# Optimization experiments

Measured on AMD Instinct MI355X. Metric: run time of the kernel, lower is better.

## Reference

```python
"""One inference step of a 2-layer hybrid streaming encoder (chunk-causal, CHUNK = 64 frames).

Per layer (pre-RMSNorm before each sub-layer, plain residual adds):
  x += 1/2 * SwiGLU_1(rms(x))                                   (macaron half-step)
  h  = rms(x); z = h @ W_in + b_in   (one combined projection, columns split into
       q | k | v | B | C | h_conv | gate_attn | gate_conv)
  a  = sliding-window (128, whole chunks) GQA with per-head attention sinks, NoPE
  c  = B * dwconv3_causal(C * h_conv)                           (short gated conv)
  x += W_o( sigmoid(gate_attn) * (a @ W_oa) + sigmoid(gate_conv) * (c @ W_oc) )
  x += 1/2 * SwiGLU_2(rms(x))                                   (macaron half-step)
Final RMSNorm.

Chunk-causal attention: a query in chunk c reads every key in chunks c-2, c-1, c.

Inputs:
  x_prompt   (BATCH, SEQ, D_MODEL)        first SEQ frames of new streams (positions 0..SEQ-1)
  x_sample   (DEC_BATCH, DEC_SEQ, D_MODEL) next frames (positions PAST_LEN..PAST_LEN+DEC_SEQ-1)
  cache_k, cache_v (DEPTH, DEC_BATCH, WIN_KEEP, N_KV_HEADS, HEAD_DIM), WIN_KEEP = min(WINDOW, PAST_LEN):
             K/V rows of positions PAST_LEN-WIN_KEEP..PAST_LEN-1
  state_conv (DEPTH, DEC_BATCH, CONV_WIDTH-1, D_CONV): last conv-input rows (C * h_conv)
  followed by the weights (stacked over DEPTH).
Returns the tuple
  (y_prompt      (BATCH, SEQ, D_MODEL),
   y_sample      (DEC_BATCH, DEC_SEQ, D_MODEL),
   new_k_prompt  (DEPTH, BATCH, WIN_KEEP, N_KV_HEADS, HEAD_DIM),
   new_v_prompt  (DEPTH, BATCH, WIN_KEEP, N_KV_HEADS, HEAD_DIM),
   new_conv_prompt (DEPTH, BATCH, CONV_WIDTH-1, D_CONV),
   new_k_sample  (DEPTH, DEC_BATCH, WIN_KEEP, N_KV_HEADS, HEAD_DIM),
   new_v_sample  (DEPTH, DEC_BATCH, WIN_KEEP, N_KV_HEADS, HEAD_DIM),
   new_conv_sample (DEPTH, DEC_BATCH, CONV_WIDTH-1, D_CONV))
"""
import jax, jax.numpy as jnp
from jax import lax

D_MODEL = 1024
BATCH = 8
SEQ = 8192
DEPTH = 2
DEC_BATCH = 16
DEC_SEQ = 32
PAST_LEN = 1024

CHUNK = 64
N_HEADS = 16
N_KV_HEADS = 2
HEAD_DIM = 64
GROUP = N_HEADS // N_KV_HEADS
Q_DIM = N_HEADS * HEAD_DIM
KV_DIM = N_KV_HEADS * HEAD_DIM
WINDOW = 128
WIN_CHUNKS = WINDOW // CHUNK
SPAN = (WIN_CHUNKS + 1) * CHUNK
D_CONV = D_MODEL
CONV_WIDTH = 3
D_FF = 2816
EPS = 1e-6
ATTN_SCALE = HEAD_DIM ** -0.5
SPLITS = (Q_DIM, KV_DIM, KV_DIM, D_CONV, D_CONV, D_CONV, D_MODEL, D_MODEL)
N_IN = sum(SPLITS)
SPLIT_AT = tuple(sum(SPLITS[:i + 1]) for i in range(len(SPLITS) - 1))


def rms_norm(x, g):
    xf = x.astype(jnp.float32)
    y = xf * lax.rsqrt(jnp.mean(xf * xf, axis=-1, keepdims=True) + EPS)
    return (y * g.astype(jnp.float32)).astype(x.dtype)


def half_ffn(x, g, w_gate, w_up, w_down):
    h = rms_norm(x, g)
    return x + 0.5 * ((jax.nn.silu(h @ w_gate) * (h @ w_up)) @ w_down)


def mixer_inputs(x, g, w_in, b_in):
    h = rms_norm(x, g)
    return jnp.split(h @ w_in + b_in, SPLIT_AT, axis=-1)


def sink_softmax(s, sink):
    m = jnp.maximum(jnp.max(s, axis=-1, keepdims=True), sink)
    e = jnp.exp(s - m)
    return e / (jnp.sum(e, axis=-1, keepdims=True) + jnp.exp(sink - m))


def banded_sink_attention(q, k, v, sinks):
    b, n = q.shape[:2]
    nc = n // CHUNK
    qc = q.reshape(b, nc, CHUNK, N_KV_HEADS, GROUP, HEAD_DIM)

    def windows(t):
        tp = jnp.pad(t.reshape(b, n, N_KV_HEADS, HEAD_DIM),
                     ((0, 0), (WIN_CHUNKS * CHUNK, 0), (0, 0), (0, 0)))
        tp = tp.reshape(b, nc + WIN_CHUNKS, CHUNK, N_KV_HEADS, HEAD_DIM)
        return jnp.concatenate([tp[:, i:i + nc] for i in range(WIN_CHUNKS + 1)], axis=2)

    kw, vw = windows(k), windows(v)
    s = jnp.einsum('bcqhgd,bcjhd->bchgqj', qc, kw,
                   preferred_element_type=jnp.float32) * ATTN_SCALE
    key_chunk = jnp.arange(nc)[:, None] - WIN_CHUNKS + jnp.arange(SPAN)[None, :] // CHUNK
    s = jnp.where((key_chunk >= 0)[None, :, None, None, None, :], s, -jnp.inf)
    sink = sinks.astype(jnp.float32).reshape(1, 1, N_KV_HEADS, GROUP, 1, 1)
    p = sink_softmax(s, sink).astype(vw.dtype)
    o = jnp.einsum('bchgqj,bcjhd->bcqhgd', p, vw)
    return o.reshape(b, n, Q_DIM)


def sample_sink_attention(q, k_all, v_all, sinks):
    b, n = q.shape[:2]
    qs = q.reshape(b, n, N_KV_HEADS, GROUP, HEAD_DIM)
    s = jnp.einsum('bqhgd,bjhd->bhgqj', qs, k_all,
                   preferred_element_type=jnp.float32) * ATTN_SCALE
    sink = sinks.astype(jnp.float32).reshape(1, N_KV_HEADS, GROUP, 1, 1)
    p = sink_softmax(s, sink).astype(v_all.dtype)
    o = jnp.einsum('bhgqj,bjhd->bqhgd', p, v_all)
    return o.reshape(b, n, Q_DIM)


def causal_dwconv(up, w, n):
    out = up[:, 0:n] * w[0]
    for j in range(1, CONV_WIDTH):
        out = out + up[:, j:j + n] * w[j]
    return out


def merge_branches(attn, conv, g_attn, g_conv, w_o_attn, w_o_conv, w_o):
    m = jax.nn.sigmoid(g_attn) * (attn @ w_o_attn) + jax.nn.sigmoid(g_conv) * (conv @ w_o_conv)
    return m @ w_o


def setup_inputs(seed: int = 0) -> dict:
    key = jax.random.key(seed)
    ks = jax.random.split(key, 24)

    def nrm(k, shape, scale):
        return jax.random.normal(k, shape, jnp.float32) * scale

    win_keep = min(WINDOW, PAST_LEN)
    return {
        "x_prompt": nrm(ks[0], (BATCH, SEQ, D_MODEL), 1.0),
        "x_sample": nrm(ks[1], (DEC_BATCH, DEC_SEQ, D_MODEL), 1.0),
        "cache_k": nrm(ks[2], (DEPTH, DEC_BATCH, win_keep, N_KV_HEADS, HEAD_DIM), 1.0),
        "cache_v": nrm(ks[3], (DEPTH, DEC_BATCH, win_keep, N_KV_HEADS, HEAD_DIM), 1.0),
        "state_conv": nrm(ks[4], (DEPTH, DEC_BATCH, CONV_WIDTH - 1, D_CONV), 1.0),
        "norm_ffn1": 1.0 + nrm(ks[5], (DEPTH, D_MODEL), 0.05),
        "w1_gate": nrm(ks[6], (DEPTH, D_MODEL, D_FF), D_MODEL ** -0.5),
        "w1_up": nrm(ks[7], (DEPTH, D_MODEL, D_FF), D_MODEL ** -0.5),
        "w1_down": nrm(ks[8], (DEPTH, D_FF, D_MODEL), D_FF ** -0.5),
        "norm_mix": 1.0 + nrm(ks[9], (DEPTH, D_MODEL), 0.05),
        "w_in": nrm(ks[10], (DEPTH, D_MODEL, N_IN), D_MODEL ** -0.5),
        "b_in": nrm(ks[11], (DEPTH, N_IN), 0.02),
        "sinks": nrm(ks[12], (DEPTH, N_HEADS), 0.5),
        "conv_w": nrm(ks[13], (DEPTH, CONV_WIDTH, D_CONV), CONV_WIDTH ** -0.5),
        "w_o_attn": nrm(ks[14], (DEPTH, Q_DIM, D_MODEL), Q_DIM ** -0.5),
        "w_o_conv": nrm(ks[15], (DEPTH, D_CONV, D_MODEL), D_CONV ** -0.5),
        "w_o": nrm(ks[16], (DEPTH, D_MODEL, D_MODEL), D_MODEL ** -0.5),
        "norm_ffn2": 1.0 + nrm(ks[17], (DEPTH, D_MODEL), 0.05),
        "w2_gate": nrm(ks[18], (DEPTH, D_MODEL, D_FF), D_MODEL ** -0.5),
        "w2_up": nrm(ks[19], (DEPTH, D_MODEL, D_FF), D_MODEL ** -0.5),
        "w2_down": nrm(ks[20], (DEPTH, D_FF, D_MODEL), D_FF ** -0.5),
        "norm_final": 1.0 + nrm(ks[21], (D_MODEL,), 0.05),
    }


def reference(x_prompt, x_sample, cache_k, cache_v, state_conv,
              norm_ffn1, w1_gate, w1_up, w1_down,
              norm_mix, w_in, b_in, sinks, conv_w, w_o_attn, w_o_conv, w_o,
              norm_ffn2, w2_gate, w2_up, w2_down, norm_final):
    xp, xs = x_prompt, x_sample
    n_p, n_s = xp.shape[1], xs.shape[1]
    keep_s = cache_k.shape[2]
    keep_p = min(WINDOW, n_p)
    kp_l, vp_l, cp_l, ks_l, vs_l, cs_l = [], [], [], [], [], []
    for l in range(DEPTH):
        xp = half_ffn(xp, norm_ffn1[l], w1_gate[l], w1_up[l], w1_down[l])
        xs = half_ffn(xs, norm_ffn1[l], w1_gate[l], w1_up[l], w1_down[l])

        q, k, v, b_gate, c_gate, h_conv, g_attn, g_conv = mixer_inputs(xp, norm_mix[l], w_in[l], b_in[l])
        attn = banded_sink_attention(q, k, v, sinks[l])
        u = c_gate * h_conv
        up = jnp.pad(u, ((0, 0), (CONV_WIDTH - 1, 0), (0, 0)))
        conv = b_gate * causal_dwconv(up, conv_w[l], n_p)
        xp = xp + merge_branches(attn, conv, g_attn, g_conv, w_o_attn[l], w_o_conv[l], w_o[l])
        bp = xp.shape[0]
        kp_l.append(k[:, n_p - keep_p:].reshape(bp, keep_p, N_KV_HEADS, HEAD_DIM))
        vp_l.append(v[:, n_p - keep_p:].reshape(bp, keep_p, N_KV_HEADS, HEAD_DIM))
        cp_l.append(u[:, n_p - (CONV_WIDTH - 1):])

        q, k, v, b_gate, c_gate, h_conv, g_attn, g_conv = mixer_inputs(xs, norm_mix[l], w_in[l], b_in[l])
        bs = xs.shape[0]
        k_all = jnp.concatenate([cache_k[l], k.reshape(bs, n_s, N_KV_HEADS, HEAD_DIM)], axis=1)
        v_all = jnp.concatenate([cache_v[l], v.reshape(bs, n_s, N_KV_HEADS, HEAD_DIM)], axis=1)
        attn = sample_sink_attention(q, k_all, v_all, sinks[l])
        u = c_gate * h_conv
        up = jnp.concatenate([state_conv[l], u], axis=1)
        conv = b_gate * causal_dwconv(up, conv_w[l], n_s)
        xs = xs + merge_branches(attn, conv, g_attn, g_conv, w_o_attn[l], w_o_conv[l], w_o[l])
        ks_l.append(k_all[:, -keep_s:])
        vs_l.append(v_all[:, -keep_s:])
        cs_l.append(up[:, -(CONV_WIDTH - 1):])

        xp = half_ffn(xp, norm_ffn2[l], w2_gate[l], w2_up[l], w2_down[l])
        xs = half_ffn(xs, norm_ffn2[l], w2_gate[l], w2_up[l], w2_down[l])

    y_prompt = rms_norm(xp, norm_final)
    y_sample = rms_norm(xs, norm_final)
    return (y_prompt, y_sample, jnp.stack(kp_l), jnp.stack(vp_l), jnp.stack(cp_l),
            jnp.stack(ks_l), jnp.stack(vs_l), jnp.stack(cs_l))
```

## Files before the change

kernel.hip:

```cpp
#include <hip/hip_runtime.h>
#include <hip/hip_cooperative_groups.h>
#include <cstdio>
#include <cstdint>
namespace cg = cooperative_groups;

constexpr int DM = 1024, DFF = 2816, NIN = 6400;
constexpr int NB = 8, SEQ = 8192, SBAT = 16, SSEQ = 32;
constexpr int MP = NB * SEQ, MS = SBAT * SSEQ, MT = MP + MS;
constexpr float EPS = 1e-6f, LOG2E = 1.4426950408889634f;
constexpr float QSCALE = 0.125f * LOG2E;

typedef float f32x2_t __attribute__((ext_vector_type(2)));
typedef __bf16 bf16x2_t __attribute__((ext_vector_type(2)));
__device__ __forceinline__ unsigned cvtpk(float lo, float hi) { f32x2_t v = {lo, hi}; bf16x2_t b = __builtin_convertvector(v, bf16x2_t); return __builtin_bit_cast(unsigned, b); }
__device__ __forceinline__ float bflo(unsigned w) { return __uint_as_float(w << 16); }
__device__ __forceinline__ float bfhi(unsigned w) { return __uint_as_float(w & 0xffff0000u); }
__device__ __forceinline__ float fast_sigmoid(float z) { return __builtin_amdgcn_rcpf(1.0f + __builtin_amdgcn_exp2f(-z * LOG2E)); }

namespace pg8 {
#define PG8_LAS __attribute__((address_space(3)))
typedef unsigned short bf16_t;
typedef short bf16x8 __attribute__((ext_vector_type(8)));
typedef float f32x4 __attribute__((ext_vector_type(4)));
typedef unsigned u32x4 __attribute__((ext_vector_type(4)));
// ... 7 lines not shown
struct Gemm { const bf16_t* A; const bf16_t* Bt; int M, N, K; };

struct StaticOrder {
    int nM, nN, nwg, G, c;
    __host__ __device__ void init(int M, int N, int G_, int c_) { nM = M / BM; nN = N / BM; nwg = nM * nN; G = G_; c = c_; }
    __host__ __device__ bool next(int i, Unit& u) const {
        const long L = (long)i * G + c; if (L >= nwg) return false;
        int wgid = (int)L; { const int q = nwg / NXCD, r = nwg % NXCD, xcd = wgid % NXCD, off = wgid / NXCD; wgid = (xcd < r ? xcd * (q + 1) : r * (q + 1) + (xcd - r) * q) + off; }
        const int nig = WGM * nN, gid = wgid / nig, fm = gid * WGM, gsz = (nM - fm) < WGM ? (nM - fm) : WGM;
        u.pm = fm + ((wgid % nig) % gsz); u.pn = (wgid % nig) / gsz; return true;
    }
    __device__ __forceinline__ void a_ready(const Unit&) const {}
    __device__ __forceinline__ void done(const Unit&) const {}
};

__device__ __forceinline__ float row_rs(const float* ss, int row) { return __builtin_amdgcn_rsqf(ss[row] * (1.0f / 1024.0f) + EPS); }

struct EpiSwiGLU {
    static constexpr bool PERM = true, AFTER_DRAIN = false;
    bf16_t* H; const float* ss;
    __device__ __forceinline__ void operator()(const f32x4 (&acc)[2][2][4][2], const Unit& u, int wr, int wc, int fr, int fq) const {
        const int row0 = u.pm * BM + wr * 64 + fr, col0 = u.pn * 128 + wc * 32 + 8 * fq;
#pragma unroll
        for (int ai = 0; ai < 2; ++ai)
#pragma unroll
            for (int m = 0; m < 4; ++m) {
                const int row = row0 + ai * HALF + m * 16; const float rs = row_rs(ss, row);
                float h[8];
#pragma unroll
                for (int n = 0; n < 2; ++n)
#pragma unroll
                    for (int e = 0; e < 4; ++e) { const float g = acc[ai][0][m][n][e] * rs, up = acc[ai][1][m][n][e] * rs; h[n * 4 + e] = g * fast_sigmoid(g) * up; }
                u32x4 w; w.x = cvtpk(h[0], h[1]); w.y = cvtpk(h[2], h[3]); w.z = cvtpk(h[4], h[5]); w.w = cvtpk(h[6], h[7]);
                *(u32x4*)(H + (size_t)row * DFF + col0) = w;
            }
    }
};

struct EpiResid {
    static constexpr bool PERM = true, AFTER_DRAIN = false;
    const float* baseP; const float* baseS; float* out; bf16_t* xb; float* ssn; float scale;
    __device__ __forceinline__ void operator()(const f32x4 (&acc)[2][2][4][2], const Unit& u, int wr, int wc, int fr, int fq) const {
        const int row0 = u.pm * BM + wr * 64 + fr, col0 = u.pn * BM + wc * 32 + 8 * fq;
#pragma unroll
        for (int ai = 0; ai < 2; ++ai)
#pragma unroll
            for (int m = 0; m < 4; ++m) {
                const int row = row0 + ai * HALF + m * 16;
                const float* b = (row < MP) ? baseP + (size_t)row * DM : baseS + (size_t)(row - MP) * DM;
                float sq = 0.f;
#pragma unroll
                for (int bj = 0; bj < 2; ++bj) {
                    const int c = col0 + bj * HALF;
                    const f32x4 b0 = *(const f32x4*)(b + c), b1 = *(const f32x4*)(b + c + 4);
                    const f32x4 o0 = b0 + acc[ai][bj][m][0] * scale, o1 = b1 + acc[ai][bj][m][1] * scale;
                    *(f32x4*)(out + (size_t)row * DM + c) = o0; *(f32x4*)(out + (size_t)row * DM + c + 4) = o1;
                    u32x4 w; w.x = cvtpk(o0[0], o0[1]); w.y = cvtpk(o0[2], o0[3]); w.z = cvtpk(o1[0], o1[1]); w.w = cvtpk(o1[2], o1[3]);
                    *(u32x4*)(xb + (size_t)row * DM + c) = w;
                    sq += (o0[0] * o0[0] + o0[1] * o0[1]) + (o0[2] * o0[2] + o0[3] * o0[3]) + (o1[0] * o1[0] + o1[1] * o1[1]) + (o1[2] * o1[2] + o1[3] * o1[3]);
                }
                sq += __shfl_xor(sq, 16); sq += __shfl_xor(sq, 32);
                if (fq == 0) unsafeAtomicAdd(ssn + row, sq);
            }
    }
};

struct EpiMixIn {
    static constexpr bool PERM = true, AFTER_DRAIN = false;
    const float* ss; const float* bias; bf16_t *Q, *KV, *BG, *U, *SA, *SC;
    __device__ __forceinline__ void operator()(const f32x4 (&acc)[2][2][4][2], const Unit& u, int wr, int wc, int fr, int fq) const {
        const int pn = u.pn; bf16_t* dst; int ld, cbase, mode; float sc = 1.f;
        if (pn < 4) { dst = Q; ld = DM; cbase = pn * 256; mode = 0; sc = QSCALE; }
        else if (pn == 4) { dst = KV; ld = 256; cbase = 0; mode = 0; }
        else if (pn < 9) { dst = BG; ld = DM; cbase = (pn - 5) * 256; mode = 0; }
        else if (pn < 17) { dst = U; ld = DM; cbase = (pn - 9) * 128; mode = 2; }
        else if (pn < 21) { dst = SA; ld = DM; cbase = (pn - 17) * 256; mode = 1; }
        else { dst = SC; ld = DM; cbase = (pn - 21) * 256; mode = 1; }
// ... 175 lines not shown
#undef PG8_WAIT_L
#undef PG8_BAR
#undef PG8_SCHED
}
}

#define GAS __attribute__((address_space(1)))
#define LAS __attribute__((address_space(3)))
typedef unsigned short bf16;
typedef float f32x4 __attribute__((ext_vector_type(4)));
typedef float f32x16 __attribute__((ext_vector_type(16)));
typedef unsigned u32x4 __attribute__((ext_vector_type(4)));
typedef short bf16x8 __attribute__((ext_vector_type(8)));
typedef short s16x4 __attribute__((ext_vector_type(4)));
constexpr size_t MiB = 1u << 20;
constexpr size_t WS_SS = 0;
constexpr size_t WS_BIAS = 3 * MiB;
constexpr size_t WS_W = 4 * MiB;
constexpr size_t E_W1GU = 0, E_W1D = E_W1GU + (size_t)2 * DFF * DM, E_WIN = E_W1D + (size_t)DM * DFF, E_WOA = E_WIN + (size_t)NIN * DM, E_WOC = E_WOA + (size_t)DM * DM,
                 E_WO = E_WOC + (size_t)DM * DM, E_W2GU = E_WO + (size_t)DM * DM, E_W2D = E_W2GU + (size_t)2 * DFF * DM, E_LAYER = E_W2D + (size_t)DM * DFF;
constexpr size_t WS_XB = 116 * MiB;
constexpr size_t ACT = (size_t)MT * DM * 2;
constexpr size_t WS_Q = 246 * MiB, WS_BG = WS_Q + ACT, WS_U = WS_BG + ACT, WS_SA = WS_U + ACT, WS_SC = WS_SA + ACT, WS_KV = WS_SC + ACT, WS_END = WS_KV + (size_t)MT * 256 * 2;
constexpr size_t WS_H = WS_Q;
static_assert(WS_W + 2 * E_LAYER * 2 <= WS_XB && WS_XB + ACT <= WS_Q && WS_H + (size_t)MT * DFF * 2 <= WS_SA && WS_END <= (size_t)1024 * MiB, "d_ws map");
constexpr size_t O_YP = 0, O_YS = (size_t)MP * DM, O_KP = O_YS + (size_t)MS * DM, O_VP = O_KP + 2 * 8 * 128 * 128, O_CP = O_VP + 2 * 8 * 128 * 128, O_KS = O_CP + 2 * 8 * 2 * 1024,
                 O_VS = O_KS + 2 * 16 * 128 * 128, O_CS = O_VS + 2 * 16 * 128 * 128, O_END = O_CS + 2 * 16 * 2 * 1024;

#ifndef MK_SKIP
#define MK_SKIP 0
#endif
constexpr int NWAVES = 8, NTHR = 512;
constexpr int LDS_BYTES = 135168;

struct Args {
    const float* x_prompt; const float* x_sample; const float* cache_k; const float* cache_v; const float* state_conv;
    const float* norm_ffn1; const float* w1_gate; const float* w1_up; const float* w1_down;
    const float* norm_mix; const float* w_in; const float* b_in; const float* sinks; const float* conv_w; const float* w_o_attn; const float* w_o_conv; const float* w_o;
    const float* norm_ffn2; const float* w2_gate; const float* w2_up; const float* w2_down; const float* norm_final;
    float* out; unsigned char* ws;
};

__device__ __forceinline__ float wave_sum(float v) {
#pragma unroll
    for (int o = 1; o < 64; o <<= 1) v += __shfl_xor(v, o);
// ... 31 lines not shown
            transpose_item((up ? a.w1_up : a.w1_gate) + (size_t)l * DM * DFF, DM, DFF, a.norm_ffn1 + l * DM, Wl + E_W1GU, gu_map(nb * 32, up), scr, kb * 64, nb * 32, lane); continue; } r -= 2 * I_G;
        if (r < I_D) { const int kb = r / 32, nb = r % 32; transpose_item(a.w1_down + (size_t)l * DFF * DM, DFF, DM, nullptr, Wl + E_W1D, nb * 32, scr, kb * 64, nb * 32, lane); continue; } r -= I_D;
        if (r < I_IN) { const int kb = r / 200, nb = r % 200; transpose_item(a.w_in + (size_t)l * DM * NIN, DM, NIN, a.norm_mix + l * DM, Wl + E_WIN, win_map(nb * 32), scr, kb * 64, nb * 32, lane); continue; } r -= I_IN;
        if (r < 3 * I_O) { const int w = r / I_O; r -= w * I_O; const int kb = r / 32, nb = r % 32; const float* src = (w == 0 ? a.w_o_attn : w == 1 ? a.w_o_conv : a.w_o) + (size_t)l * DM * DM;
            transpose_item(src, DM, DM, nullptr, Wl + (w == 0 ? E_WOA : w == 1 ? E_WOC : E_WO), nb * 32, scr, kb * 64, nb * 32, lane); continue; } r -= 3 * I_O;
        if (r < 2 * I_G) { const int up = r >= I_G; if (up) r -= I_G; const int kb = r / 88, nb = r % 88;
            transpose_item((up ? a.w2_up : a.w2_gate) + (size_t)l * DM * DFF, DM, DFF, a.norm_ffn2 + l * DM, Wl + E_W2GU, gu_map(nb * 32, up), scr, kb * 64, nb * 32, lane); continue; } r -= 2 * I_G;
        { const int kb = r / 32, nb = r % 32; transpose_item(a.w2_down + (size_t)l * DFF * DM, DFF, DM, nullptr, Wl + E_W2D, nb * 32, scr, kb * 64, nb * 32, lane); }
    }
    float* ss = (float*)(a.ws + WS_SS); bf16* XB = (bf16*)(a.ws + WS_XB);
    for (int m = gw; m < MT; m += NGW) {
        const float* xr = (m < MP) ? a.x_prompt + (size_t)m * DM : a.x_sample + (size_t)(m - MP) * DM;
        f32x4 v[4]; float s = 0.f;
#pragma unroll
        for (int j = 0; j < 4; ++j) { v[j] = ((const f32x4*)xr)[lane + 64 * j]; s += (v[j].x * v[j].x + v[j].y * v[j].y) + (v[j].z * v[j].z + v[j].w * v[j].w); }
        s = wave_sum(s); if (lane == 0) ss[m] = s;
        unsigned long long* o8 = (unsigned long long*)(XB + (size_t)m * DM) + lane;
#pragma unroll
        for (int j = 0; j < 4; ++j) o8[64 * j] = (unsigned long long)cvtpk(v[j].x, v[j].y) | ((unsigned long long)cvtpk(v[j].z, v[j].w) << 32);
    }
    const int gt = blockIdx.x * NTHR + tid, NGT = gridDim.x * NTHR;
    for (int i = gt; i < 6 * MT; i += NGT) ss[MT + i] = 0.f;
    float* bp = (float*)(a.ws + WS_BIAS);
    for (int i = gt; i < 2 * NIN; i += NGT) { const int l = i / NIN, n = i - l * NIN; bp[l * NIN + win_map(n)] = a.b_in[i]; }
}

constexpr int KS_STRIDE = 144, VT_STRIDE = 408;
constexpr int LDS_KS = 0, LDS_VT = 192 * KS_STRIDE, LDS_WSF = LDS_VT + 64 * VT_STRIDE, ATT_LDS = LDS_WSF + NWAVES * 32 * 4;
constexpr int N_ATT_ITEMS = 32 + NB * 128 * 2;
__device__ __forceinline__ int crow(int r, int hi) { return (r & 3) + 8 * (r >> 2) + 4 * hi; }

__device__ __forceinline__ void attn_item(LAS unsigned char* lds, bf16* QO, const bf16* KV, const float* ck, const float* cv, const float* sinks, int item, int tid, int lane, int wave) {
    int qrow0, nqb, blo, bhi, h, sb = 0; long kvrow0 = 0; bool sample;
    if (item < 32) { sample = true; sb = item >> 1; h = item & 1; qrow0 = MP + sb * 32; nqb = 1; blo = 0; bhi = 5; }
    else { sample = false; const int it = item - 32; h = it & 1; const int c = (it >> 1) & 127, b = it >> 8; qrow0 = b * SEQ + c * 64; nqb = 2; blo = c >= 2 ? 0 : 2 * (2 - c); bhi = 6; kvrow0 = (long)b * SEQ + (long)(c - 2) * 64; }
    for (int ch = tid; ch < 1536; ch += NTHR) {
        const int j = ch >> 3, dg = ch & 7, blk = j >> 5;
        if (blk >= blo && blk < bhi) {
            u32x4 kx, vx;
            if (sample && j < 128) {
                const size_t o = ((size_t)(sb * 128 + j)) * 128 + h * 64 + dg * 8;
                const f32x4 k0 = *(const f32x4*)(ck + o), k1 = *(const f32x4*)(ck + o + 4), v0 = *(const f32x4*)(cv + o), v1 = *(const f32x4*)(cv + o + 4);
                kx.x = cvtpk(k0[0], k0[1]); kx.y = cvtpk(k0[2], k0[3]); kx.z = cvtpk(k1[0], k1[1]); kx.w = cvtpk(k1[2], k1[3]);
                vx.x = cvtpk(v0[0], v0[1]); vx.y = cvtpk(v0[2], v0[3]); vx.z = cvtpk(v1[0], v1[1]); vx.w = cvtpk(v1[2], v1[3]);
            } else {
                const long row = sample ? (long)(MP + sb * 32 + (j - 128)) : kvrow0 + j;
                const bf16* p = KV + (size_t)row * 256 + h * 64 + dg * 8;
                kx = *(const u32x4*)p; vx = *(const u32x4*)(p + 128);
            }
            *(LAS u32x4*)(lds + LDS_KS + j * KS_STRIDE + dg * 16) = kx;
            LAS unsigned short* vt = (LAS unsigned short*)(lds + LDS_VT + (dg * 8) * VT_STRIDE + j * 2);
            vt[0 * (VT_STRIDE / 2)] = (unsigned short)(vx.x & 0xffffu); vt[1 * (VT_STRIDE / 2)] = (unsigned short)(vx.x >> 16);
            vt[2 * (VT_STRIDE / 2)] = (unsigned short)(vx.y & 0xffffu); vt[3 * (VT_STRIDE / 2)] = (unsigned short)(vx.y >> 16);
            vt[4 * (VT_STRIDE / 2)] = (unsigned short)(vx.z & 0xffffu); vt[5 * (VT_STRIDE / 2)] = (unsigned short)(vx.z >> 16);
            vt[6 * (VT_STRIDE / 2)] = (unsigned short)(vx.w & 0xffffu); vt[7 * (VT_STRIDE / 2)] = (unsigned short)(vx.w >> 16);
        }
    }
    __syncthreads();
    const int r32 = lane & 31, hi = lane >> 5, head = h * 8 + wave;
    const float sink2 = sinks[head] * LOG2E;
    LAS float* wsf = (LAS float*)(lds + LDS_WSF) + wave * 32;
    for (int qb = 0; qb < nqb; ++qb) {
        bf16* qp = QO + (size_t)(qrow0 + qb * 32 + r32) * DM + head * 64 + hi * 8;
        bf16x8 qf[4];
#pragma unroll
        for (int d0 = 0; d0 < 4; ++d0) qf[d0] = *(const bf16x8*)(qp + d0 * 16);
        f32x16 s[6];
#pragma unroll
        for (int kvb = 0; kvb < 6; ++kvb) {
            if (kvb >= blo && kvb < bhi) {
                f32x16 acc;
#pragma unroll
                for (int i = 0; i < 16; ++i) acc[i] = 0.f;
#pragma unroll
                for (int d0 = 0; d0 < 4; ++d0) { const bf16x8 kf = *(const LAS bf16x8*)(lds + LDS_KS + (kvb * 32 + r32) * KS_STRIDE + d0 * 32 + hi * 16);
                    acc = __builtin_amdgcn_mfma_f32_32x32x16_bf16(kf, qf[d0], acc, 0, 0, 0); }
                s[kvb] = acc;
            } else {
// ... 25 lines not shown
                    u32x4 pw; pw.x = cvtpk(s[kvb][8 * st + 0], s[kvb][8 * st + 1]); pw.y = cvtpk(s[kvb][8 * st + 2], s[kvb][8 * st + 3]);
                    pw.z = cvtpk(s[kvb][8 * st + 4], s[kvb][8 * st + 5]); pw.w = cvtpk(s[kvb][8 * st + 6], s[kvb][8 * st + 7]);
                    const bf16x8 pf = __builtin_bit_cast(bf16x8, pw);
#pragma unroll
                    for (int db = 0; db < 2; ++db) {
                        const LAS unsigned char* vp = lds + LDS_VT + (db * 32 + r32) * VT_STRIDE + (kvb * 32 + 16 * st + 4 * hi) * 2;
                        const s16x4 lo = *(const LAS s16x4*)vp, hh = *(const LAS s16x4*)(vp + 16);
                        const bf16x8 vf = __builtin_shufflevector(lo, hh, 0, 1, 2, 3, 4, 5, 6, 7);
                        o[db] = __builtin_amdgcn_mfma_f32_32x32x16_bf16(pf, vf, o[db], 0, 0, 0);
                    }
                }
            }
        }
        if (hi == 0) wsf[r32] = l;
        LDS_WAIT(); __builtin_amdgcn_wave_barrier(); asm volatile("" ::: "memory");
        bf16* op = QO + (size_t)(qrow0 + qb * 32) * DM + head * 64 + r32;
#pragma unroll
        for (int i = 0; i < 16; ++i) {
            const int q = crow(i, hi); const float rl = __builtin_amdgcn_rcpf(wsf[q]);
            const unsigned w0 = cvtpk(o[0][i] * rl, o[1][i] * rl);
            op[(size_t)q * DM] = (unsigned short)(w0 & 0xffffu); op[(size_t)q * DM + 32] = (unsigned short)(w0 >> 16);
        }
        LDS_WAIT(); __builtin_amdgcn_wave_barrier(); asm volatile("" ::: "memory");
    }
    __syncthreads();
}

__device__ __forceinline__ void conv_chunk(bf16* BG, const bf16* U, const float* cw, const float* st  , int chunk, int tid) {
    const int cgp = tid & 127, rsub = tid >> 7, c0 = cgp * 8;
    const int t0 = chunk * 16 + rsub * 4;
    float w[3][8];
// ... 41 lines not shown
        int r = i;
        if (r < 2 * N_KP) { const int v = r >= N_KP; if (v) r -= N_KP; const int e = r * 4, hd = e & 127, j = (e >> 7) & 127, b = e >> 14;
            *(f32x4*)(out + (v ? O_VP : O_KP) + (size_t)l * 8 * 128 * 128 + e) = bf4(KV + (size_t)(b * SEQ + SEQ - 128 + j) * 256 + v * 128 + hd); continue; } r -= 2 * N_KP;
        if (r < N_CP) { const int e = r * 4, c = e & 1023, ii = (e >> 10) & 1, b = e >> 11;
            *(f32x4*)(out + O_CP + (size_t)l * 8 * 2 * 1024 + e) = bf4(U + (size_t)(b * SEQ + SEQ - 2 + ii) * DM + c); continue; } r -= N_CP;
        if (r < 2 * N_KS) { const int v = r >= N_KS; if (v) r -= N_KS; const int e = r * 4, hd = e & 127, j = (e >> 7) & 127, b = e >> 14;
            f32x4 val;
            if (j < 96) val = *(const f32x4*)((v ? a.cache_v : a.cache_k) + ((size_t)(l * 16 + b) * 128 + 32 + j) * 128 + hd);
            else val = bf4(KV + (size_t)(MP + b * SSEQ + j - 96) * 256 + v * 128 + hd);
            *(f32x4*)(out + (v ? O_VS : O_KS) + (size_t)l * 16 * 128 * 128 + e) = val; continue; } r -= 2 * N_KS;
        { const int e = r * 4, c = e & 1023, ii = (e >> 10) & 1, b = e >> 11;
            *(f32x4*)(out + O_CS + (size_t)l * 16 * 2 * 1024 + e) = bf4(U + (size_t)(MP + b * SSEQ + SSEQ - 2 + ii) * DM + c); }
    }
}

__device__ __forceinline__ int opaque_tid() { int t = threadIdx.x; asm volatile("" : "+v"(t)); return t; }
__global__ void __launch_bounds__(NTHR, 2) fwd_megakernel(Args a) {
    extern __shared__ __attribute__((aligned(16))) unsigned char lds_raw[];
    LAS unsigned char* lds = (LAS unsigned char*)lds_raw;
    cg::grid_group grid = cg::this_grid();
    const int G = gridDim.x, bx = blockIdx.x;
    unsigned char* ws = a.ws;
    float* ss = (float*)(ws + WS_SS);
    bf16* XB = (bf16*)(ws + WS_XB); bf16* H = (bf16*)(ws + WS_H);
    bf16 *Q = (bf16*)(ws + WS_Q), *BG = (bf16*)(ws + WS_BG), *U = (bf16*)(ws + WS_U), *SA = (bf16*)(ws + WS_SA), *SC = (bf16*)(ws + WS_SC), *KV = (bf16*)(ws + WS_KV);
    float* xout = a.out;

#if !(MK_SKIP & 1)
    { const int tid = opaque_tid(), lane = tid & 63, wave = __builtin_amdgcn_readfirstlane(tid >> 6); prologue(a, lds, tid, lane, wave); }
#endif
    grid.sync();

#pragma nounroll
    for (int l = 0; l < 2; ++l) {
        const bf16* Wl = (const bf16*)(ws + WS_W) + (size_t)l * E_LAYER;
#if !(MK_SKIP & 2)
        { pg8::Gemm g{XB, Wl + E_W1GU, MT, 2 * DFF, DM}; pg8::StaticOrder S; S.init(MT, 2 * DFF, G, bx); pg8::EpiSwiGLU E{H, ss + (size_t)(3 * l) * MT};
          pg8::gemm_phase<pg8::EpiSwiGLU, pg8::StaticOrder, true, true>(lds, g, S, E); }
#endif
        grid.sync();
#if !(MK_SKIP & 4)
        { pg8::Gemm g{H, Wl + E_W1D, MT, DM, DFF}; pg8::StaticOrder S; S.init(MT, DM, G, bx);
          pg8::EpiResid E{l == 0 ? a.x_prompt : xout, l == 0 ? a.x_sample : xout + (size_t)MP * DM, xout, XB, ss + (size_t)(3 * l + 1) * MT, 0.5f};
          pg8::gemm_phase<pg8::EpiResid, pg8::StaticOrder, true, true>(lds, g, S, E); }
#endif
        grid.sync();
#if !(MK_SKIP & 8)
        { pg8::Gemm g{XB, Wl + E_WIN, MT, NIN, DM}; pg8::StaticOrder S; S.init(MT, NIN, G, bx);
          pg8::EpiMixIn E{ss + (size_t)(3 * l + 1) * MT, (const float*)(ws + WS_BIAS) + l * NIN, Q, KV, BG, U, SA, SC};
          pg8::gemm_phase<pg8::EpiMixIn, pg8::StaticOrder, true, true>(lds, g, S, E); }
#endif
        grid.sync();
#if !(MK_SKIP & 16)
        { const int tid = opaque_tid(), lane = tid & 63, wave = __builtin_amdgcn_readfirstlane(tid >> 6);
          const float* ck = a.cache_k + (size_t)l * 16 * 128 * 128; const float* cv = a.cache_v + (size_t)l * 16 * 128 * 128;
          for (int it = bx; it < N_ATT_ITEMS; it += G) attn_item(lds, Q, KV, ck, cv, a.sinks + l * 16, it, tid, lane, wave);
          for (int ch = bx; ch < MT / 16; ch += G) conv_chunk(BG, U, a.conv_w + (size_t)l * 3 * DM, a.state_conv + (size_t)l * 16 * 2 * DM, ch, tid);
          state_copies(a, l, KV, U, bx * NTHR + tid, G * NTHR); }
#endif
        grid.sync();
#if !(MK_SKIP & 32)
        { pg8::Gemm g{Q, Wl + E_WOA, MT, DM, DM}; pg8::StaticOrder S; S.init(MT, DM, G, bx); pg8::EpiGate E{SA, nullptr};
          pg8::gemm_phase<pg8::EpiGate, pg8::StaticOrder, true, true>(lds, g, S, E); }
        { pg8::Gemm g{BG, Wl + E_WOC, MT, DM, DM}; pg8::StaticOrder S; S.init(MT, DM, G, bx); pg8::EpiGate E{SC, SA};
          pg8::gemm_phase<pg8::EpiGate, pg8::StaticOrder, true, true>(lds, g, S, E); }
#endif
        grid.sync();
#if !(MK_SKIP & 64)
        { pg8::Gemm g{SC, Wl + E_WO, MT, DM, DM}; pg8::StaticOrder S; S.init(MT, DM, G, bx);
          pg8::EpiResid E{xout, xout + (size_t)MP * DM, xout, XB, ss + (size_t)(3 * l + 2) * MT, 1.0f};
          pg8::gemm_phase<pg8::EpiResid, pg8::StaticOrder, true, true>(lds, g, S, E); }
#endif
        grid.sync();
#if !(MK_SKIP & 128)
        { pg8::Gemm g{XB, Wl + E_W2GU, MT, 2 * DFF, DM}; pg8::StaticOrder S; S.init(MT, 2 * DFF, G, bx); pg8::EpiSwiGLU E{H, ss + (size_t)(3 * l + 2) * MT};
          pg8::gemm_phase<pg8::EpiSwiGLU, pg8::StaticOrder, true, true>(lds, g, S, E); }
#endif
        grid.sync();
#if !(MK_SKIP & 256)
        { pg8::Gemm g{H, Wl + E_W2D, MT, DM, DFF}; pg8::StaticOrder S; S.init(MT, DM, G, bx);
          pg8::EpiResid E{xout, xout + (size_t)MP * DM, xout, XB, ss + (size_t)(3 * l + 3) * MT, 0.5f};
          pg8::gemm_phase<pg8::EpiResid, pg8::StaticOrder, true, true>(lds, g, S, E); }
#endif
        grid.sync();
    }
    { const int tid = opaque_tid(), lane = tid & 63, wave = __builtin_amdgcn_readfirstlane(tid >> 6);
      const int gw = bx * NWAVES + wave, NGW = G * NWAVES; const float* ssf = ss + (size_t)6 * MT;
      f32x4 gv[4];
#pragma unroll
      for (int j = 0; j < 4; ++j) gv[j] = ((const f32x4*)a.norm_final)[lane + 64 * j];
      for (int m = gw; m < MT; m += NGW) { const float rs = __builtin_amdgcn_rsqf(ssf[m] * (1.0f / 1024.0f) + EPS); f32x4* xr = (f32x4*)(xout + (size_t)m * DM);
#pragma unroll
          for (int j = 0; j < 4; ++j) { const f32x4 v = xr[lane + 64 * j]; xr[lane + 64 * j] = v * rs * gv[j]; } } }
}

extern "C" void kernel_launch(void* const* d_in, const int* in_sizes, int n_in, void* d_out, int out_size, void* d_ws, size_t ws_size, hipStream_t stream) {
    static int grid = 0;
    if (grid == 0) {
        if (n_in != 22 || in_sizes[0] != MP * DM || (size_t)out_size != O_END || ws_size < WS_END) { fprintf(stderr, "kernel_launch: unexpected shapes (n_in %d, in0 %d, out %d, ws %zu)\n", n_in, n_in > 0 ? in_sizes[0] : -1, out_size, ws_size); grid = -1; return; }
        int dev = 0, cus = 0, per_cu = 0;
        hipGetDevice(&dev); hipDeviceGetAttribute(&cus, hipDeviceAttributeMultiprocessorCount, dev);
        if (hipFuncSetAttribute((const void*)fwd_megakernel, hipFuncAttributeMaxDynamicSharedMemorySize, LDS_BYTES) != hipSuccess) { fprintf(stderr, "kernel_launch: hipFuncSetAttribute failed\n"); grid = -1; return; }
        if (hipOccupancyMaxActiveBlocksPerMultiprocessor(&per_cu, (const void*)fwd_megakernel, NTHR, LDS_BYTES) != hipSuccess || per_cu < 1) { fprintf(stderr, "kernel_launch: occupancy query says %d\n", per_cu); per_cu = 1; }
        (void)hipGetLastError();
        grid = cus;
    }
    if (grid < 0) return;
    Args a{};
    a.x_prompt = (const float*)d_in[0]; a.x_sample = (const float*)d_in[1]; a.cache_k = (const float*)d_in[2]; a.cache_v = (const float*)d_in[3]; a.state_conv = (const float*)d_in[4];
    a.norm_ffn1 = (const float*)d_in[5]; a.w1_gate = (const float*)d_in[6]; a.w1_up = (const float*)d_in[7]; a.w1_down = (const float*)d_in[8];
    a.norm_mix = (const float*)d_in[9]; a.w_in = (const float*)d_in[10]; a.b_in = (const float*)d_in[11]; a.sinks = (const float*)d_in[12]; a.conv_w = (const float*)d_in[13];
    a.w_o_attn = (const float*)d_in[14]; a.w_o_conv = (const float*)d_in[15]; a.w_o = (const float*)d_in[16];
    a.norm_ffn2 = (const float*)d_in[17]; a.w2_gate = (const float*)d_in[18]; a.w2_up = (const float*)d_in[19]; a.w2_down = (const float*)d_in[20]; a.norm_final = (const float*)d_in[21];
    a.out = (float*)d_out; a.ws = (unsigned char*)d_ws;
// ... 5 lines not shown
```

Before: 8.672 ms.

## Replace grid.sync with XCD-hierarchical barrier, keep residual in bf16, slot sum-of-squares

Replaces every cooperative grid.sync between GEMM phases with a two-level barrier. Blocks first gather per XCD, then one representative per XCD meets at the top level, which cuts cross-die atomic traffic. The residual stream is now kept only in bf16 (XB) instead of an fp32 copy in the output, so the residual epilogues read and write half the bytes. The final norm rebuilds fp32 from bf16, which adds rounding error to the residual stream. Per-row sum-of-squares atomics are replaced by per-tile slot writes into a 16-wide array that the readers reduce. The custom barrier relies on spin loops with a timeout.

```diff
diff --git a/kernel.hip b/kernel.hip
--- a/kernel.hip
+++ b/kernel.hip
@@ -45,7 +45,9 @@
     __device__ __forceinline__ void done(const Unit&) const {}
 };
 
-__device__ __forceinline__ float row_rs(const float* ss, int row) { return __builtin_amdgcn_rsqf(ss[row] * (1.0f / 1024.0f) + EPS); }
+__device__ __forceinline__ float row_rs(const float* ss, int row) { const f32x4* p = (const f32x4*)(ss + (size_t)row * 16); const f32x4 a = p[0], b = p[1], c = p[2], d = p[3];
+    const float s = ((a[0] + a[1]) + (a[2] + a[3])) + ((b[0] + b[1]) + (b[2] + b[3])) + ((c[0] + c[1]) + (c[2] + c[3])) + ((d[0] + d[1]) + (d[2] + d[3]));
+    return __builtin_amdgcn_rsqf(s * (1.0f / 1024.0f) + EPS); }
 
 struct EpiSwiGLU {
     static constexpr bool PERM = true, AFTER_DRAIN = false;
@@ -70,7 +72,7 @@
 
 struct EpiResid {
     static constexpr bool PERM = true, AFTER_DRAIN = false;
-    const float* baseP; const float* baseS; float* out; bf16_t* xb; float* ssn; float scale;
+    bf16_t* xb; float* ssn; float scale;
     __device__ __forceinline__ void operator()(const f32x4 (&acc)[2][2][4][2], const Unit& u, int wr, int wc, int fr, int fq) const {
         const int row0 = u.pm * BM + wr * 64 + fr, col0 = u.pn * BM + wc * 32 + 8 * fq;
 #pragma unroll
@@ -78,20 +80,20 @@
 #pragma unroll
             for (int m = 0; m < 4; ++m) {
                 const int row = row0 + ai * HALF + m * 16;
-                const float* b = (row < MP) ? baseP + (size_t)row * DM : baseS + (size_t)(row - MP) * DM;
+                bf16_t* xr = xb + (size_t)row * DM + col0;
+                const u32x4 g0 = *(const u32x4*)xr, g1 = *(const u32x4*)(xr + HALF);
                 float sq = 0.f;
 #pragma unroll
                 for (int bj = 0; bj < 2; ++bj) {
-                    const int c = col0 + bj * HALF;
-                    const f32x4 b0 = *(const f32x4*)(b + c), b1 = *(const f32x4*)(b + c + 4);
-                    const f32x4 o0 = b0 + acc[ai][bj][m][0] * scale, o1 = b1 + acc[ai][bj][m][1] * scale;
-                    *(f32x4*)(out + (size_t)row * DM + c) = o0; *(f32x4*)(out + (size_t)row * DM + c + 4) = o1;
-                    u32x4 w; w.x = cvtpk(o0[0], o0[1]); w.y = cvtpk(o0[2], o0[3]); w.z = cvtpk(o1[0], o1[1]); w.w = cvtpk(o1[2], o1[3]);
-                    *(u32x4*)(xb + (size_t)row * DM + c) = w;
-                    sq += (o0[0] * o0[0] + o0[1] * o0[1]) + (o0[2] * o0[2] + o0[3] * o0[3]) + (o1[0] * o1[0] + o1[1] * o1[1]) + (o1[2] * o1[2] + o1[3] * o1[3]);
+                    const u32x4 g = bj ? g1 : g0; const f32x4 p0 = acc[ai][bj][m][0], p1 = acc[ai][bj][m][1];
+                    const float o0 = bflo(g.x) + scale * p0[0], o1 = bfhi(g.x) + scale * p0[1], o2 = bflo(g.y) + scale * p0[2], o3 = bfhi(g.y) + scale * p0[3];
+                    const float o4 = bflo(g.z) + scale * p1[0], o5 = bfhi(g.z) + scale * p1[1], o6 = bflo(g.w) + scale * p1[2], o7 = bfhi(g.w) + scale * p1[3];
+                    u32x4 w; w.x = cvtpk(o0, o1); w.y = cvtpk(o2, o3); w.z = cvtpk(o4, o5); w.w = cvtpk(o6, o7);
+                    *(u32x4*)(xr + bj * HALF) = w;
+                    sq += (o0 * o0 + o1 * o1) + (o2 * o2 + o3 * o3) + (o4 * o4 + o5 * o5) + (o6 * o6 + o7 * o7);
                 }
                 sq += __shfl_xor(sq, 16); sq += __shfl_xor(sq, 32);
-                if (fq == 0) unsafeAtomicAdd(ssn + row, sq);
+                if (fq == 0) ssn[(size_t)row * 16 + u.pn * 4 + wc] = sq;
             }
     }
 };
@@ -297,7 +299,8 @@
 typedef short bf16x8 __attribute__((ext_vector_type(8)));
 typedef short s16x4 __attribute__((ext_vector_type(4)));
 constexpr size_t MiB = 1u << 20;
-constexpr size_t WS_SS = 0;
+constexpr size_t WS_SS = 960 * MiB;
+constexpr size_t WS_BAR = 2 * MiB;
 constexpr size_t WS_BIAS = 3 * MiB;
 constexpr size_t WS_W = 4 * MiB;
 constexpr size_t E_W1GU = 0, E_W1D = E_W1GU + (size_t)2 * DFF * DM, E_WIN = E_W1D + (size_t)DM * DFF, E_WOA = E_WIN + (size_t)NIN * DM, E_WOC = E_WOA + (size_t)DM * DM,
@@ -306,12 +309,15 @@
 constexpr size_t ACT = (size_t)MT * DM * 2;
 constexpr size_t WS_Q = 246 * MiB, WS_BG = WS_Q + ACT, WS_U = WS_BG + ACT, WS_SA = WS_U + ACT, WS_SC = WS_SA + ACT, WS_KV = WS_SC + ACT, WS_END = WS_KV + (size_t)MT * 256 * 2;
 constexpr size_t WS_H = WS_Q;
-static_assert(WS_W + 2 * E_LAYER * 2 <= WS_XB && WS_XB + ACT <= WS_Q && WS_H + (size_t)MT * DFF * 2 <= WS_SA && WS_END <= (size_t)1024 * MiB, "d_ws map");
+static_assert(WS_W + 2 * E_LAYER * 2 <= WS_XB && WS_XB + ACT <= WS_Q && WS_H + (size_t)MT * DFF * 2 <= WS_SA && WS_END <= WS_SS && WS_SS + (size_t)7 * MT * 64 <= (size_t)1024 * MiB, "d_ws map");
 constexpr size_t O_YP = 0, O_YS = (size_t)MP * DM, O_KP = O_YS + (size_t)MS * DM, O_VP = O_KP + 2 * 8 * 128 * 128, O_CP = O_VP + 2 * 8 * 128 * 128, O_KS = O_CP + 2 * 8 * 2 * 1024,
                  O_VS = O_KS + 2 * 16 * 128 * 128, O_CS = O_VS + 2 * 16 * 128 * 128, O_END = O_CS + 2 * 16 * 2 * 1024;
 
 #ifndef MK_SKIP
 #define MK_SKIP 0
+#endif
+#ifndef MK_DUP
+#define MK_DUP 0
 #endif
 constexpr int NWAVES = 8, NTHR = 512;
 constexpr int LDS_BYTES = 135168;
@@ -373,13 +379,13 @@
         f32x4 v[4]; float s = 0.f;
 #pragma unroll
         for (int j = 0; j < 4; ++j) { v[j] = ((const f32x4*)xr)[lane + 64 * j]; s += (v[j].x * v[j].x + v[j].y * v[j].y) + (v[j].z * v[j].z + v[j].w * v[j].w); }
-        s = wave_sum(s); if (lane == 0) ss[m] = s;
+        s = wave_sum(s); if (lane < 16) ss[(size_t)m * 16 + lane] = (lane == 0) ? s : 0.f;
         unsigned long long* o8 = (unsigned long long*)(XB + (size_t)m * DM) + lane;
 #pragma unroll
         for (int j = 0; j < 4; ++j) o8[64 * j] = (unsigned long long)cvtpk(v[j].x, v[j].y) | ((unsigned long long)cvtpk(v[j].z, v[j].w) << 32);
     }
     const int gt = blockIdx.x * NTHR + tid, NGT = gridDim.x * NTHR;
-    for (int i = gt; i < 6 * MT; i += NGT) ss[MT + i] = 0.f;
+    { unsigned* bw = (unsigned*)(a.ws + WS_BAR); for (int i = gt; i < 3456  ; i += NGT) bw[i] = 0u; }
     float* bp = (float*)(a.ws + WS_BIAS);
     for (int i = gt; i < 2 * NIN; i += NGT) { const int l = i / NIN, n = i - l * NIN; bp[l * NIN + win_map(n)] = a.b_in[i]; }
 }
@@ -389,7 +395,7 @@
 constexpr int N_ATT_ITEMS = 32 + NB * 128 * 2;
 __device__ __forceinline__ int crow(int r, int hi) { return (r & 3) + 8 * (r >> 2) + 4 * hi; }
 
-__device__ __forceinline__ void attn_item(LAS unsigned char* lds, bf16* QO, const bf16* KV, const float* ck, const float* cv, const float* sinks, int item, int tid, int lane, int wave) {
+__device__ __forceinline__ void attn_item(LAS unsigned char* lds, const bf16* QI, bf16* AO, const bf16* KV, const float* ck, const float* cv, const float* sinks, int item, int tid, int lane, int wave) {
     int qrow0, nqb, blo, bhi, h, sb = 0; long kvrow0 = 0; bool sample;
     if (item < 32) { sample = true; sb = item >> 1; h = item & 1; qrow0 = MP + sb * 32; nqb = 1; blo = 0; bhi = 5; }
     else { sample = false; const int it = item - 32; h = it & 1; const int c = (it >> 1) & 127, b = it >> 8; qrow0 = b * SEQ + c * 64; nqb = 2; blo = c >= 2 ? 0 : 2 * (2 - c); bhi = 6; kvrow0 = (long)b * SEQ + (long)(c - 2) * 64; }
@@ -420,7 +426,7 @@
     const float sink2 = sinks[head] * LOG2E;
     LAS float* wsf = (LAS float*)(lds + LDS_WSF) + wave * 32;
     for (int qb = 0; qb < nqb; ++qb) {
-        bf16* qp = QO + (size_t)(qrow0 + qb * 32 + r32) * DM + head * 64 + hi * 8;
+        const bf16* qp = QI + (size_t)(qrow0 + qb * 32 + r32) * DM + head * 64 + hi * 8;
         bf16x8 qf[4];
 #pragma unroll
         for (int d0 = 0; d0 < 4; ++d0) qf[d0] = *(const bf16x8*)(qp + d0 * 16);
@@ -476,7 +482,7 @@
         }
         if (hi == 0) wsf[r32] = l;
         LDS_WAIT(); __builtin_amdgcn_wave_barrier(); asm volatile("" ::: "memory");
-        bf16* op = QO + (size_t)(qrow0 + qb * 32) * DM + head * 64 + r32;
+        bf16* op = AO + (size_t)(qrow0 + qb * 32) * DM + head * 64 + r32;
 #pragma unroll
         for (int i = 0; i < 16; ++i) {
             const int q = crow(i, hi); const float rl = __builtin_amdgcn_rcpf(wsf[q]);
@@ -548,11 +554,83 @@
     }
 }
 
+#define RLX_AGENT __ATOMIC_RELAXED, __HIP_MEMORY_SCOPE_AGENT
+#define XB_TMO      128
+#define XB_XCNT(j)  (256  + 64 * (j))
+#define XB_XSUB(j)  (1280 + 64 * (j))
+#define XB_XGEN(j)  (2304 + 64 * (j))
+#define XB_TOP      3328
+#define XB_TOPGEN   3392
+#define XCD_BAR_WORDS 3456
+#define XB_SPIN_CAP (1u << 18)
+
+__device__ __forceinline__ unsigned xb_ld(unsigned* p)              { return __hip_atomic_load(p, __ATOMIC_RELAXED, __HIP_MEMORY_SCOPE_AGENT); }
+__device__ __forceinline__ unsigned xb_add(unsigned* p, unsigned v) { return __hip_atomic_fetch_add(p, v, __ATOMIC_RELAXED, __HIP_MEMORY_SCOPE_AGENT); }
+__device__ __forceinline__ unsigned xb_xcc_id() { return (unsigned)__builtin_amdgcn_s_getreg((3 << 11) | 20) & 0xFu; }
+#define XB_SPIN(cond, bar) do { unsigned _sp = 0; while (cond) { __builtin_amdgcn_s_sleep(1); \
+    if ((++_sp & 255u) == 0u) { if (xb_ld(&(bar)[XB_TMO])) break; if (_sp > XB_SPIN_CAP) { atomicAdd(&(bar)[XB_TMO], 1u); break; } } } } while (0)
+
+struct XcdBarrier {
+    unsigned* bar; unsigned x;
+    volatile LAS unsigned* st;
+};
+
+__device__ __forceinline__ XcdBarrier xcd_barrier_post(unsigned* bar, volatile LAS unsigned* st) {
+    XcdBarrier b; b.bar = bar; b.x = xb_xcc_id(); b.st = st;
+    if (threadIdx.x == 0) (void)xb_add(&bar[XB_XCNT(b.x)], 1u);
+    return b;
+}
+__device__ __forceinline__ void xcd_barrier_complete(unsigned* bar, unsigned x, unsigned& nloc, unsigned& nx) {
+    const unsigned G = gridDim.x * gridDim.y * gridDim.z;
+    unsigned sum, cnt, mine, sp = 0u;
+    for (;;) {
+        sum = 0u; cnt = 0u; mine = 0u;
+#pragma unroll
+        for (unsigned j = 0; j < 16; ++j) { const unsigned c = xb_ld(&bar[XB_XCNT(j)]); sum += c; cnt += (c > 0u) ? 1u : 0u; mine = (j == x) ? c : mine; }
+        if (sum == G) break;
+        __builtin_amdgcn_s_sleep(1);
+        if ((++sp & 255u) == 0u) { if (xb_ld(&bar[XB_TMO])) break; if (sp > XB_SPIN_CAP) { atomicAdd(&bar[XB_TMO], 1u); break; } }
+    }
+    nloc = mine > 0u ? mine : 1u; nx = cnt > 0u ? cnt : 1u;
+}
+
+__device__ __forceinline__ void xcd_barrier(const XcdBarrier& b) {
+    asm volatile("s_waitcnt vmcnt(0)" ::: "memory");
+    __syncthreads();
+    if (threadIdx.x == 0) {
+        unsigned* bar = b.bar;
+        __builtin_amdgcn_s_waitcnt(0);
+        unsigned nloc = b.st[0], nx = b.st[1];
+        if (nloc == 0u) { xcd_barrier_complete(bar, b.x, nloc, nx); b.st[0] = nloc; b.st[1] = nx; }
+        const unsigned old = xb_add(&bar[XB_XSUB(b.x)], 1u);
+        const unsigned gen = old / nloc;
+        if (old + 1u == (gen + 1u) * nloc) {
+            __builtin_amdgcn_fence(__ATOMIC_RELEASE, "agent");
+            asm volatile("s_waitcnt vmcnt(0)" ::: "memory");
+            const unsigned og = xb_add(&bar[XB_TOP], 1u);
+            const unsigned tg = og / nx;
+            if (og + 1u == (tg + 1u) * nx) xb_add(&bar[XB_TOPGEN], 1u);
+            else XB_SPIN(xb_ld(&bar[XB_TOPGEN]) == tg, bar);
+            __builtin_amdgcn_fence(__ATOMIC_ACQUIRE, "agent");
+            xb_add(&bar[XB_XGEN(b.x)], 1u);
+            asm volatile("s_waitcnt vmcnt(0)" ::: "memory");
+        } else {
+            XB_SPIN(xb_ld(&bar[XB_XGEN(b.x)]) == gen, bar);
+            __builtin_amdgcn_fence(__ATOMIC_ACQUIRE, "agent");
+            asm volatile("s_waitcnt vmcnt(0)" ::: "memory");
+        }
+    }
+    __syncthreads();
+}
+
 __device__ __forceinline__ int opaque_tid() { int t = threadIdx.x; asm volatile("" : "+v"(t)); return t; }
 __global__ void __launch_bounds__(NTHR, 2) fwd_megakernel(Args a) {
     extern __shared__ __attribute__((aligned(16))) unsigned char lds_raw[];
     LAS unsigned char* lds = (LAS unsigned char*)lds_raw;
     cg::grid_group grid = cg::this_grid();
+    volatile LAS unsigned* bar_st = (volatile LAS unsigned*)(lds + 131072 + 64);
+    if (threadIdx.x < 2) bar_st[threadIdx.x] = 0u;
+    __syncthreads();
     const int G = gridDim.x, bx = blockIdx.x;
     unsigned char* ws = a.ws;
     float* ss = (float*)(ws + WS_SS);
@@ -561,77 +639,88 @@
     float* xout = a.out;
 
 #if !(MK_SKIP & 1)
-    { const int tid = opaque_tid(), lane = tid & 63, wave = __builtin_amdgcn_readfirstlane(tid >> 6); prologue(a, lds, tid, lane, wave); }
+    { const int tid = opaque_tid(), lane = tid & 63, wave = __builtin_amdgcn_readfirstlane(tid >> 6); prologue(a, lds, tid, lane, wave);
+      if (MK_DUP & 1) { __syncthreads(); prologue(a, lds, tid, lane, wave); } }
 #endif
     grid.sync();
+    const XcdBarrier bar = xcd_barrier_post((unsigned*)(a.ws + WS_BAR), bar_st);
 
 #pragma nounroll
     for (int l = 0; l < 2; ++l) {
         const bf16* Wl = (const bf16*)(ws + WS_W) + (size_t)l * E_LAYER;
 #if !(MK_SKIP & 2)
-        { pg8::Gemm g{XB, Wl + E_W1GU, MT, 2 * DFF, DM}; pg8::StaticOrder S; S.init(MT, 2 * DFF, G, bx); pg8::EpiSwiGLU E{H, ss + (size_t)(3 * l) * MT};
-          pg8::gemm_phase<pg8::EpiSwiGLU, pg8::StaticOrder, true, true>(lds, g, S, E); }
-#endif
-        grid.sync();
+        { pg8::Gemm g{XB, Wl + E_W1GU, MT, 2 * DFF, DM}; pg8::StaticOrder S; S.init(MT, 2 * DFF, G, bx); pg8::EpiSwiGLU E{H, ss + (size_t)(3 * l) * MT * 16};
+          pg8::gemm_phase<pg8::EpiSwiGLU, pg8::StaticOrder, true, true>(lds, g, S, E);
+          if (MK_DUP & 2) pg8::gemm_phase<pg8::EpiSwiGLU, pg8::StaticOrder, true, true>(lds, g, S, E); }
+#endif
+        xcd_barrier(bar);
+        if (MK_DUP & 8) xcd_barrier(bar);
 #if !(MK_SKIP & 4)
         { pg8::Gemm g{H, Wl + E_W1D, MT, DM, DFF}; pg8::StaticOrder S; S.init(MT, DM, G, bx);
-          pg8::EpiResid E{l == 0 ? a.x_prompt : xout, l == 0 ? a.x_sample : xout + (size_t)MP * DM, xout, XB, ss + (size_t)(3 * l + 1) * MT, 0.5f};
+          pg8::EpiResid E{XB, ss + (size_t)(3 * l + 1) * MT * 16, 0.5f};
           pg8::gemm_phase<pg8::EpiResid, pg8::StaticOrder, true, true>(lds, g, S, E); }
 #endif
-        grid.sync();
+        xcd_barrier(bar);
+        if (MK_DUP & 8) xcd_barrier(bar);
 #if !(MK_SKIP & 8)
         { pg8::Gemm g{XB, Wl + E_WIN, MT, NIN, DM}; pg8::StaticOrder S; S.init(MT, NIN, G, bx);
-          pg8::EpiMixIn E{ss + (size_t)(3 * l + 1) * MT, (const float*)(ws + WS_BIAS) + l * NIN, Q, KV, BG, U, SA, SC};
+          pg8::EpiMixIn E{ss + (size_t)(3 * l + 1) * MT * 16, (const float*)(ws + WS_BIAS) + l * NIN, Q, KV, BG, U, SA, SC};
           pg8::gemm_phase<pg8::EpiMixIn, pg8::StaticOrder, true, true>(lds, g, S, E); }
 #endif
-        grid.sync();
+        xcd_barrier(bar);
+        if (MK_DUP & 8) xcd_barrier(bar);
 #if !(MK_SKIP & 16)
         { const int tid = opaque_tid(), lane = tid & 63, wave = __builtin_amdgcn_readfirstlane(tid >> 6);
           const float* ck = a.cache_k + (size_t)l * 16 * 128 * 128; const float* cv = a.cache_v + (size_t)l * 16 * 128 * 128;
-          for (int it = bx; it < N_ATT_ITEMS; it += G) attn_item(lds, Q, KV, ck, cv, a.sinks + l * 16, it, tid, lane, wave);
+          for (int it = bx; it < N_ATT_ITEMS; it += G) attn_item(lds, Q, Q, KV, ck, cv, a.sinks + l * 16, it, tid, lane, wave);
           for (int ch = bx; ch < MT / 16; ch += G) conv_chunk(BG, U, a.conv_w + (size_t)l * 3 * DM, a.state_conv + (size_t)l * 16 * 2 * DM, ch, tid);
           state_copies(a, l, KV, U, bx * NTHR + tid, G * NTHR); }
 #endif
-        grid.sync();
+        xcd_barrier(bar);
+        if (MK_DUP & 8) xcd_barrier(bar);
 #if !(MK_SKIP & 32)
         { pg8::Gemm g{Q, Wl + E_WOA, MT, DM, DM}; pg8::StaticOrder S; S.init(MT, DM, G, bx); pg8::EpiGate E{SA, nullptr};
           pg8::gemm_phase<pg8::EpiGate, pg8::StaticOrder, true, true>(lds, g, S, E); }
         { pg8::Gemm g{BG, Wl + E_WOC, MT, DM, DM}; pg8::StaticOrder S; S.init(MT, DM, G, bx); pg8::EpiGate E{SC, SA};
           pg8::gemm_phase<pg8::EpiGate, pg8::StaticOrder, true, true>(lds, g, S, E); }
 #endif
-        grid.sync();
+        xcd_barrier(bar);
+        if (MK_DUP & 8) xcd_barrier(bar);
 #if !(MK_SKIP & 64)
         { pg8::Gemm g{SC, Wl + E_WO, MT, DM, DM}; pg8::StaticOrder S; S.init(MT, DM, G, bx);
-          pg8::EpiResid E{xout, xout + (size_t)MP * DM, xout, XB, ss + (size_t)(3 * l + 2) * MT, 1.0f};
+          pg8::EpiResid E{XB, ss + (size_t)(3 * l + 2) * MT * 16, 1.0f};
           pg8::gemm_phase<pg8::EpiResid, pg8::StaticOrder, true, true>(lds, g, S, E); }
 #endif
-        grid.sync();
+        xcd_barrier(bar);
+        if (MK_DUP & 8) xcd_barrier(bar);
 #if !(MK_SKIP & 128)
-        { pg8::Gemm g{XB, Wl + E_W2GU, MT, 2 * DFF, DM}; pg8::StaticOrder S; S.init(MT, 2 * DFF, G, bx); pg8::EpiSwiGLU E{H, ss + (size_t)(3 * l + 2) * MT};
+        { pg8::Gemm g{XB, Wl + E_W2GU, MT, 2 * DFF, DM}; pg8::StaticOrder S; S.init(MT, 2 * DFF, G, bx); pg8::EpiSwiGLU E{H, ss + (size_t)(3 * l + 2) * MT * 16};
           pg8::gemm_phase<pg8::EpiSwiGLU, pg8::StaticOrder, true, true>(lds, g, S, E); }
 #endif
-        grid.sync();
+        xcd_barrier(bar);
+        if (MK_DUP & 8) xcd_barrier(bar);
 #if !(MK_SKIP & 256)
         { pg8::Gemm g{H, Wl + E_W2D, MT, DM, DFF}; pg8::StaticOrder S; S.init(MT, DM, G, bx);
-          pg8::EpiResid E{xout, xout + (size_t)MP * DM, xout, XB, ss + (size_t)(3 * l + 3) * MT, 0.5f};
+          pg8::EpiResid E{XB, ss + (size_t)(3 * l + 3) * MT * 16, 0.5f};
           pg8::gemm_phase<pg8::EpiResid, pg8::StaticOrder, true, true>(lds, g, S, E); }
 #endif
-        grid.sync();
+        xcd_barrier(bar);
+        if (MK_DUP & 8) xcd_barrier(bar);
     }
     { const int tid = opaque_tid(), lane = tid & 63, wave = __builtin_amdgcn_readfirstlane(tid >> 6);
-      const int gw = bx * NWAVES + wave, NGW = G * NWAVES; const float* ssf = ss + (size_t)6 * MT;
+      const int gw = bx * NWAVES + wave, NGW = G * NWAVES; const float* ssf = ss + (size_t)6 * MT * 16;
       f32x4 gv[4];
 #pragma unroll
       for (int j = 0; j < 4; ++j) gv[j] = ((const f32x4*)a.norm_final)[lane + 64 * j];
-      for (int m = gw; m < MT; m += NGW) { const float rs = __builtin_amdgcn_rsqf(ssf[m] * (1.0f / 1024.0f) + EPS); f32x4* xr = (f32x4*)(xout + (size_t)m * DM);
-#pragma unroll
-          for (int j = 0; j < 4; ++j) { const f32x4 v = xr[lane + 64 * j]; xr[lane + 64 * j] = v * rs * gv[j]; } } }
+      for (int m = gw; m < MT; m += NGW) { const float rs = pg8::row_rs(ssf, m); f32x4* yr = (f32x4*)(xout + (size_t)m * DM); const uint2* xr = (const uint2*)(XB + (size_t)m * DM);
+#pragma unroll
+          for (int j = 0; j < 4; ++j) { const uint2 w = xr[lane + 64 * j]; const f32x4 v = (f32x4){bflo(w.x), bfhi(w.x), bflo(w.y), bfhi(w.y)}; yr[lane + 64 * j] = v * rs * gv[j]; } } }
 }
 
 extern "C" void kernel_launch(void* const* d_in, const int* in_sizes, int n_in, void* d_out, int out_size, void* d_ws, size_t ws_size, hipStream_t stream) {
     static int grid = 0;
     if (grid == 0) {
-        if (n_in != 22 || in_sizes[0] != MP * DM || (size_t)out_size != O_END || ws_size < WS_END) { fprintf(stderr, "kernel_launch: unexpected shapes (n_in %d, in0 %d, out %d, ws %zu)\n", n_in, n_in > 0 ? in_sizes[0] : -1, out_size, ws_size); grid = -1; return; }
+        if (n_in != 22 || in_sizes[0] != MP * DM || (size_t)out_size != O_END || ws_size < WS_SS + (size_t)7 * MT * 64) { fprintf(stderr, "kernel_launch: unexpected shapes (n_in %d, in0 %d, out %d, ws %zu)\n", n_in, n_in > 0 ? in_sizes[0] : -1, out_size, ws_size); grid = -1; return; }
         int dev = 0, cus = 0, per_cu = 0;
         hipGetDevice(&dev); hipDeviceGetAttribute(&cus, hipDeviceAttributeMultiprocessorCount, dev);
         if (hipFuncSetAttribute((const void*)fwd_megakernel, hipFuncAttributeMaxDynamicSharedMemorySize, LDS_BYTES) != hipSuccess) { fprintf(stderr, "kernel_launch: hipFuncSetAttribute failed\n"); grid = -1; return; }
```

After: 8.204 ms. 5.4% less time.
